# Performance work log

Measured on AMD Instinct MI355X. Metric: run time of the kernel, lower is better.

## Reference

```python
"""Hybrid bidirectional encoder trunk (2 layers) applied to two request groups with shared weights.

Layer 0 (even): macaron half-SwiGLU -> [Conformer conv module | Hyena-2 bidirectional long conv] as parallel
                channel groups (one combined input projection, one output projection) -> macaron half-SwiGLU.
Layer 1 (odd):  macaron half-SwiGLU -> windowed GQA (+-128 tokens, ALiBi, per-head sink logit) -> macaron half-SwiGLU.
Every sub-layer: RMSNorm pre-norm, adaLN shift/scale/gate from a per-sequence conditioning vector. Final RMSNorm.

Inputs:  x_prompt (BATCH, SEQ, D_MODEL), x_sample (DEC_BATCH, DEC_SEQ, D_MODEL),
         c_prompt (BATCH, D_MODEL), c_sample (DEC_BATCH, D_MODEL), weights.
Outputs: (y_prompt (BATCH, SEQ, D_MODEL), y_sample (DEC_BATCH, DEC_SEQ, D_MODEL)).
"""
import math
import jax, jax.numpy as jnp
from jax import lax
import numpy as np

D_MODEL = 1024
BATCH = 2
SEQ = 16384
DEPTH = 2
DEC_BATCH = 1
DEC_SEQ = 16384

N_EVEN = (DEPTH + 1) // 2
N_ODD = DEPTH // 2
N_SUB = 3
D_FF = 2816
EPS = 1e-6
D_A = D_MODEL // 2
CONV_W = 31
D_B = D_MODEL // 2
HY_ORDER = 2
HY_SHORT = 3
HY_EMB = 33
HY_BANDS = (HY_EMB - 1) // 2
HY_HIDDEN = 64
HY_FAST_PCT = 0.3
HY_SLOW_PCT = 1.5
HY_TARGET = 1e-2
D_AB_IN = 2 * D_A + (HY_ORDER + 1) * D_B
N_HEADS = 16
N_KV = 4
GROUP = N_HEADS // N_KV
HEAD_DIM = 64
WINDOW = 128
BLOCK = 128
NEG = -1e30


def rms_norm(x, g):
    xf = x.astype(jnp.float32)
    y = xf * lax.rsqrt(jnp.mean(xf * xf, axis=-1, keepdims=True) + EPS)
    return (y * g.astype(jnp.float32)).astype(x.dtype)


def layer_norm(x, g, b):
    xf = x.astype(jnp.float32)
    mu = jnp.mean(xf, axis=-1, keepdims=True)
    var = jnp.mean(jnp.square(xf - mu), axis=-1, keepdims=True)
    y = (xf - mu) * lax.rsqrt(var + EPS)
    return (y * g.astype(jnp.float32) + b.astype(jnp.float32)).astype(x.dtype)


def modulate(h, shift, scale):
    return h * (1 + scale[:, None, :]) + shift[:, None, :]


def swiglu(h, w_in, w_out):
    g, u = jnp.split(h @ w_in, 2, axis=-1)
    return (jax.nn.silu(g) * u) @ w_out


def depthwise_conv(x, w, b):
    pad = w.shape[0] // 2
    y = lax.conv_general_dilated(
        x, w[:, None, :].astype(x.dtype), window_strides=(1,), padding=[(pad, pad)],
        dimension_numbers=("NWC", "WIO", "NWC"), feature_group_count=x.shape[-1])
    return y + b.astype(x.dtype)


def hyena_filters_freq(L, w1, b1, w2, b2, w3, freq):
    """Implicit two-sided filters for positions 0..L-1, returned as rfft over length 2L: (L+1, ORDER, D_B)."""
    f32 = jnp.float32
    t = jnp.linspace(0.0, 1.0, L, dtype=f32)
    w = 2.0 * math.pi * jnp.arange(L, dtype=f32) / L
    bands = jnp.linspace(1e-4, HY_BANDS - 1, HY_BANDS, dtype=f32)
    fw = w[:, None] * bands[None, :]
    feats = jnp.concatenate([t[:, None], jnp.cos(fw), -jnp.sin(fw)], axis=-1)
    fr = freq.astype(f32)
    h = jnp.sin(fr * (feats @ w1.astype(f32) + b1.astype(f32)))
    h = jnp.sin(fr * (h @ w2.astype(f32) + b2.astype(f32)))
    h = (h @ w3.astype(f32)).reshape(L, 2, HY_ORDER, D_B)
    max_decay = math.log(HY_TARGET) / HY_FAST_PCT
    min_decay = math.log(HY_TARGET) / HY_SLOW_PCT
    deltas = jnp.abs(jnp.linspace(min_decay, max_decay, D_B, dtype=f32))
    h = h * jnp.exp(-t[:, None] * deltas[None, :])[:, None, None, :]
    fwd, bwd = h[:, 0], h[:, 1]
    k = jnp.concatenate([fwd, jnp.zeros((1, HY_ORDER, D_B), f32), bwd[1:][::-1]], axis=0)
    k = k * lax.rsqrt(jnp.sum(k * k, axis=0, keepdims=True) + EPS)
    return jnp.fft.rfft(k, axis=0)


def fft_long_conv(z, k_f, skip):
    L = z.shape[1]
    zf = z.astype(jnp.float32)
    y = jnp.fft.irfft(jnp.fft.rfft(zf, n=2 * L, axis=1) * k_f[None], n=2 * L, axis=1)[:, :L]
    return (y + zf * skip.astype(jnp.float32)).astype(z.dtype)


def conv_hyena_mixer(h, w_in, conv_w, conv_b, ln_g, ln_b, short_w, short_b,
                     hw1, hb1, hw2, hb2, hw3, hfreq, hskip, w_out):
    L = h.shape[1]
    proj = h @ w_in
    a, bp = proj[..., :2 * D_A], proj[..., 2 * D_A:]
    a = jax.nn.glu(a, axis=-1)
    a = jax.nn.silu(layer_norm(depthwise_conv(a, conv_w, conv_b), ln_g, ln_b))
    bp = depthwise_conv(bp, short_w, short_b)
    v, x1, x2 = jnp.split(bp, 3, axis=-1)
    k_f = hyena_filters_freq(L, hw1, hb1, hw2, hb2, hw3, hfreq)
    z = x1 * fft_long_conv(v, k_f[:, 0], hskip[0])
    z = x2 * fft_long_conv(z, k_f[:, 1], hskip[1])
    return jnp.concatenate([a, z], axis=-1) @ w_out


def alibi_slopes():
    return np.asarray([2.0 ** (-8.0 * (i + 1) / N_HEADS) for i in range(N_HEADS)], np.float32)


def window_attention(h, w_qkv, sink, w_out):
    B, L, _ = h.shape
    nb = L // BLOCK
    qkv = h @ w_qkv
    nq, nk = N_HEADS * HEAD_DIM, N_KV * HEAD_DIM
    q = qkv[..., :nq].reshape(B, nb, BLOCK, N_KV, GROUP, HEAD_DIM)
    k = qkv[..., nq:nq + nk].reshape(B, L, N_KV, HEAD_DIM)
    v = qkv[..., nq + nk:].reshape(B, L, N_KV, HEAD_DIM)

    def band(t):
        tp = jnp.pad(t, ((0, 0), (BLOCK, BLOCK), (0, 0), (0, 0))).reshape(B, nb + 2, BLOCK, N_KV, HEAD_DIM)
        return jnp.concatenate([tp[:, :-2], tp[:, 1:-1], tp[:, 2:]], axis=2)

    kb, vb = band(k), band(v)
    s = jnp.einsum("bnqkgd,bnskd->bnkgqs", q, kb).astype(jnp.float32) * (HEAD_DIM ** -0.5)
    qi = np.arange(BLOCK)[:, None]
    kj = np.arange(3 * BLOCK)[None, :]
    dist = kj - BLOCK - qi
    kpos = (np.arange(nb)[:, None, None] - 1) * BLOCK + kj[None]
    valid = (np.abs(dist)[None] <= WINDOW) & (kpos >= 0) & (kpos < L)
    slopes = jnp.asarray(alibi_slopes()).reshape(N_KV, GROUP)
    bias = -slopes[:, :, None, None] * jnp.asarray(np.abs(dist), jnp.float32)[None, None]
    s = jnp.where(jnp.asarray(valid)[None, :, None, None], s + bias[None, None], NEG)
    snk = sink.astype(jnp.float32).reshape(N_KV, GROUP)[None, None, :, :, None]
    m = jnp.maximum(jnp.max(s, axis=-1), snk)
    p = jnp.exp(s - m[..., None])
    denom = jnp.sum(p, axis=-1) + jnp.exp(snk - m)
    o = jnp.einsum("bnkgqs,bnskd->bnqkgd", p, vb.astype(jnp.float32))
    o = o / jnp.moveaxis(denom, 4, 2)[..., None]
    return o.reshape(B, L, N_HEADS * HEAD_DIM).astype(h.dtype) @ w_out


def trunk(x, c, ada_w, ada_b, norm_g, ffn_w_in, ffn_w_out, final_g,
          ab_w_in, conv_w, conv_b, conv_ln_g, conv_ln_b, hy_short_w, hy_short_b,
          hy_w1, hy_b1, hy_w2, hy_b2, hy_w3, hy_freq, hy_skip, ab_w_out,
          attn_w_qkv, attn_sink, attn_w_out):
    cs = jax.nn.silu(c)
    for i in range(DEPTH):
        mod = cs @ ada_w[i] + ada_b[i]
        sh1, sc1, g1, sh2, sc2, g2, sh3, sc3, g3 = jnp.split(mod, 3 * N_SUB, axis=-1)
        h = modulate(rms_norm(x, norm_g[i, 0]), sh1, sc1)
        x = x + 0.5 * g1[:, None, :] * swiglu(h, ffn_w_in[i, 0], ffn_w_out[i, 0])
        h = modulate(rms_norm(x, norm_g[i, 1]), sh2, sc2)
        j = i // 2
        if i % 2 == 0:
            y = conv_hyena_mixer(h, ab_w_in[j], conv_w[j], conv_b[j], conv_ln_g[j], conv_ln_b[j],
                                 hy_short_w[j], hy_short_b[j], hy_w1[j], hy_b1[j], hy_w2[j], hy_b2[j],
                                 hy_w3[j], hy_freq[j], hy_skip[j], ab_w_out[j])
        else:
            y = window_attention(h, attn_w_qkv[j], attn_sink[j], attn_w_out[j])
        x = x + g2[:, None, :] * y
        h = modulate(rms_norm(x, norm_g[i, 2]), sh3, sc3)
        x = x + 0.5 * g3[:, None, :] * swiglu(h, ffn_w_in[i, 1], ffn_w_out[i, 1])
    return rms_norm(x, final_g)


def setup_inputs(seed: int = 0) -> dict:
    key = jax.random.key(seed)
    ks = iter(jax.random.split(key, 40))
    f32 = jnp.float32

    def nrm(shape, scale):
        return jax.random.normal(next(ks), shape, f32) * scale

    D = D_MODEL
    return {
        "x_prompt": nrm((BATCH, SEQ, D), 1.0),
        "x_sample": nrm((DEC_BATCH, DEC_SEQ, D), 1.0),
        "c_prompt": nrm((BATCH, D), 1.0),
        "c_sample": nrm((DEC_BATCH, D), 1.0),
        "ada_w": nrm((DEPTH, D, 3 * N_SUB * D), 0.02),
        "ada_b": nrm((DEPTH, 3 * N_SUB * D), 0.02),
        "norm_g": 1.0 + nrm((DEPTH, N_SUB, D), 0.05),
        "ffn_w_in": nrm((DEPTH, 2, D, 2 * D_FF), D ** -0.5),
        "ffn_w_out": nrm((DEPTH, 2, D_FF, D), D_FF ** -0.5),
        "final_g": 1.0 + nrm((D,), 0.05),
        "ab_w_in": nrm((N_EVEN, D, D_AB_IN), D ** -0.5),
        "conv_w": nrm((N_EVEN, CONV_W, D_A), CONV_W ** -0.5),
        "conv_b": nrm((N_EVEN, D_A), 0.02),
        "conv_ln_g": 1.0 + nrm((N_EVEN, D_A), 0.05),
        "conv_ln_b": nrm((N_EVEN, D_A), 0.02),
        "hy_short_w": nrm((N_EVEN, HY_SHORT, (HY_ORDER + 1) * D_B), HY_SHORT ** -0.5),
        "hy_short_b": nrm((N_EVEN, (HY_ORDER + 1) * D_B), 0.02),
        "hy_w1": nrm((N_EVEN, HY_EMB, HY_HIDDEN), HY_EMB ** -0.5),
        "hy_b1": nrm((N_EVEN, HY_HIDDEN), 0.1),
        "hy_w2": nrm((N_EVEN, HY_HIDDEN, HY_HIDDEN), HY_HIDDEN ** -0.5),
        "hy_b2": nrm((N_EVEN, HY_HIDDEN), 0.1),
        "hy_w3": nrm((N_EVEN, HY_HIDDEN, 2 * HY_ORDER * D_B), HY_HIDDEN ** -0.5),
        "hy_freq": 1.0 + nrm((N_EVEN, HY_HIDDEN), 0.1),
        "hy_skip": nrm((N_EVEN, HY_ORDER, D_B), 0.1),
        "ab_w_out": nrm((N_EVEN, D_A + D_B, D), (D_A + D_B) ** -0.5),
        "attn_w_qkv": nrm((N_ODD, D, (N_HEADS + 2 * N_KV) * HEAD_DIM), D ** -0.5),
        "attn_sink": nrm((N_ODD, N_HEADS), 0.5),
        "attn_w_out": nrm((N_ODD, N_HEADS * HEAD_DIM, D), (N_HEADS * HEAD_DIM) ** -0.5),
    }


def reference(x_prompt, x_sample, c_prompt, c_sample, ada_w, ada_b, norm_g, ffn_w_in, ffn_w_out,
              final_g, ab_w_in, conv_w, conv_b, conv_ln_g, conv_ln_b, hy_short_w, hy_short_b,
              hy_w1, hy_b1, hy_w2, hy_b2, hy_w3, hy_freq, hy_skip, ab_w_out,
              attn_w_qkv, attn_sink, attn_w_out):
    y_prompt = trunk(x_prompt, c_prompt, ada_w, ada_b, norm_g, ffn_w_in, ffn_w_out, final_g,
                     ab_w_in, conv_w, conv_b, conv_ln_g, conv_ln_b, hy_short_w, hy_short_b,
                     hy_w1, hy_b1, hy_w2, hy_b2, hy_w3, hy_freq, hy_skip, ab_w_out,
                     attn_w_qkv, attn_sink, attn_w_out)
    y_sample = trunk(x_sample, c_sample, ada_w, ada_b, norm_g, ffn_w_in, ffn_w_out, final_g,
                     ab_w_in, conv_w, conv_b, conv_ln_g, conv_ln_b, hy_short_w, hy_short_b,
                     hy_w1, hy_b1, hy_w2, hy_b2, hy_w3, hy_freq, hy_skip, ab_w_out,
                     attn_w_qkv, attn_sink, attn_w_out)
    return (y_prompt, y_sample)
```

## Files before the change

kernel.hip:

```cpp
#include <hip/hip_runtime.h>
#include <hip/hip_cooperative_groups.h>
#include <cstdio>
namespace cg = cooperative_groups;

#ifndef PM
#define PM 0xffff
#endif
#define EN(b) ((PM >> (b)) & 1)
#ifndef RM
#define RM 0
#endif
#define REP(b) for (int rep_ = 0; rep_ < 1 + ((RM >> (b)) & 1); ++rep_)
#ifndef N_LAUNCH_MODE
#define N_LAUNCH_MODE 1
#endif

#define LAS __attribute__((address_space(3)))
typedef unsigned short bf16_t;
typedef short bf16x8 __attribute__((ext_vector_type(8)));
typedef float f32x4 __attribute__((ext_vector_type(4)));
typedef float f32x16 __attribute__((ext_vector_type(16)));
typedef unsigned u32x4 __attribute__((ext_vector_type(4)));
typedef unsigned u32x2 __attribute__((ext_vector_type(2)));
typedef __bf16 bf16x2v __attribute__((ext_vector_type(2)));
// ... 275 lines not shown
#pragma unroll
                    for (int bj = 0; bj < 2; ++bj)
#pragma unroll
                        for (int n = 0; n < 2; ++n)
#pragma unroll
                            for (int j = 0; j < 4; ++j)
                                ObT[((size_t)(seq * 1536 + c0 + bj * 128 + 4 * n + j) << 14) + nn] = f2bf(acc[ai][bj][m][n][j]);
                }
        }
    }
};
template <bool SRC_F32> struct EpiResid {
    static constexpr bool PERM = true;
    const float* xs0; const float* xs1; const bf16_t* xbs; bf16_t* xbo; const float* gate; float scale;
    __device__ __forceinline__ void operator()(const f32x4 (&acc)[2][2][4][2], const pg8::Unit& u, int wr, int wc, int fr, int fq) const {
        const int row0 = u.pm * 256 + wr * 64 + fr, col0 = u.pn * 256 + wc * 32 + 8 * fq;
        const int seq = (u.pm * 256) >> 14;
        const float* gb = gate + seq * 9216 + col0;
        const float* sf = (seq < 2 ? xs0 + (size_t)row0 * 1024 : xs1 + (size_t)(row0 - 32768) * 1024) + col0;
        const size_t ob = (size_t)row0 * 1024 + col0;
#pragma unroll
        for (int bj = 0; bj < 2; ++bj) {
            const f32x4 g0 = *(const f32x4*)(gb + bj * 128) * scale, g1 = *(const f32x4*)(gb + bj * 128 + 4) * scale;
#pragma unroll
            for (int ai = 0; ai < 2; ++ai)
#pragma unroll
                for (int m = 0; m < 4; ++m) {
                    const size_t off = (size_t)(ai * 128 + m * 16) * 1024 + bj * 128;
                    f32x4 x0, x1;
                    if (SRC_F32) { x0 = *(const f32x4*)(sf + off); x1 = *(const f32x4*)(sf + off + 4); }
                    else { const u32x4 q = *(const u32x4*)(xbs + ob + off); x0 = (f32x4){bf_lo(q.x), bf_hi(q.x), bf_lo(q.y), bf_hi(q.y)}; x1 = (f32x4){bf_lo(q.z), bf_hi(q.z), bf_lo(q.w), bf_hi(q.w)}; }
                    const f32x4 y0 = x0 + g0 * acc[ai][bj][m][0], y1 = x1 + g1 * acc[ai][bj][m][1];
                    u32x4 w; w.x = pk_bf16(y0[0], y0[1]); w.y = pk_bf16(y0[2], y0[3]); w.z = pk_bf16(y1[0], y1[1]); w.w = pk_bf16(y1[2], y1[3]);
                    *(u32x4*)(xbo + ob + off) = w;
                }
        }
    }
};

__device__ void convert_weights(const Args& a, LAS float* tile) {
    const int tid = opaque_tid();
    unsigned char* ws = a.ws;
    for (int ti = blockIdx.x; ti < 9984; ti += gridDim.x) {
        const float* src; bf16_t* dst; int K, N, mode = 0, lt;
        if (ti < 5632) { const int mi = ti / 1408; lt = ti % 1408; src = a.in[7] + (size_t)mi * 1024 * 5632; dst = (bf16_t*)(ws + WS_WIN) + (size_t)mi * 5632 * 1024; K = 1024; N = 5632; mode = 1; }
        else if (ti < 8448) { const int mi = (ti - 5632) / 704; lt = (ti - 5632) % 704; src = a.in[8] + (size_t)mi * 2816 * 1024; dst = (bf16_t*)(ws + WS_WOUT) + (size_t)mi * 1024 * 2816; K = 2816; N = 1024; }
        else if (ti < 9088) { lt = ti - 8448; src = a.in[10]; dst = (bf16_t*)(ws + WS_WABIN); K = 1024; N = 2560; }
        else if (ti < 9344) { lt = ti - 9088; src = a.in[24]; dst = (bf16_t*)(ws + WS_WABOUT); K = 1024; N = 1024; }
        else if (ti < 9728) { lt = ti - 9344; src = a.in[25]; dst = (bf16_t*)(ws + WS_WQKV); K = 1024; N = 1536; }
        else { lt = ti - 9728; src = a.in[27]; dst = (bf16_t*)(ws + WS_WATTO); K = 1024; N = 1024; }
        const int nkt = K / 64;
        const int kt = lt % nkt, ntp = lt / nkt;
        const int k0 = kt * 64, np0 = ntp * 64;
        int n0 = np0;
        if (mode == 1) { const int pn = np0 >> 8, bj = (np0 >> 7) & 1, c0 = np0 & 127; n0 = bj * DFF + 128 * pn + c0; }
        __syncthreads();
#pragma unroll
        for (int i = 0; i < 8; ++i) { const int k = (tid >> 6) + 8 * i, n = tid & 63; tile[k * 65 + n] = src[(size_t)(k0 + k) * N + n0 + n]; }
        __syncthreads();
        const int nn = tid >> 3, kk = (tid & 7) * 8;
        float v[8];
#pragma unroll
        for (int j = 0; j < 8; ++j) v[j] = tile[(kk + j) * 65 + nn];
        u32x4 w; w.x = pk_bf16(v[0], v[1]); w.y = pk_bf16(v[2], v[3]); w.z = pk_bf16(v[4], v[5]); w.w = pk_bf16(v[6], v[7]);
        *(u32x4*)(dst + (size_t)(np0 + nn) * K + k0 + kk) = w;
    }
    __syncthreads();
}

__device__ void ada_phase(const Args& a, LAS float* lf) {
    const int tid = opaque_tid(), lane = tid & 63, w = tid >> 6;
    LAS float* cs = lf; LAS float* red = lf + 3072;
    float* mod = (float*)(a.ws + WS_MOD);
    __syncthreads();
    for (int i = tid; i < 3072; i += 512) { const int s = i >> 10, k = i & 1023; const float c = s < 2 ? a.in[2][s * 1024 + k] : a.in[3][k]; cs[i] = c * fsigmoid(c); }
    __syncthreads();
    for (int item = blockIdx.x; item < 288; item += gridDim.x) {
        const int layer = item / 144, cgp = item % 144, col = cgp * 64 + lane;
        const float* W = a.in[4] + (size_t)layer * 1024 * 9216 + col;
        float a0 = 0.f, a1 = 0.f, a2 = 0.f;
#pragma unroll 8
        for (int k = w * 128; k < w * 128 + 128; ++k) { const float wv = W[(size_t)k * 9216]; a0 += cs[k] * wv; a1 += cs[1024 + k] * wv; a2 += cs[2048 + k] * wv; }
        red[(w * 3 + 0) * 64 + lane] = a0; red[(w * 3 + 1) * 64 + lane] = a1; red[(w * 3 + 2) * 64 + lane] = a2;
        __syncthreads();
        if (tid < 192) { const int s = tid >> 6; float sum = 0.f;
#pragma unroll
            for (int ww = 0; ww < 8; ++ww) sum += red[(ww * 3 + s) * 64 + lane];
            mod[(size_t)(layer * 3 + s) * 9216 + cgp * 64 + lane] = sum + a.in[5][layer * 9216 + cgp * 64 + lane]; }
        __syncthreads();
    }
}

__device__ void filter_phase(const Args& a, LAS float* lf) {
    const int tid = opaque_tid();
    LAS float* feats = lf;
    LAS float* h1 = lf + 64 * 33;
    LAS float* h2T = h1 + 64 * 65;
    const float* w1 = a.in[17]; const float* b1 = a.in[18]; const float* w2 = a.in[19]; const float* b2 = a.in[20]; const float* w3 = a.in[21]; const float* fr = a.in[22];
    half_t* KT = (half_t*)(a.ws + WS_KT);
    for (int item = blockIdx.x; item < 256; item += gridDim.x) {
        const int p0 = item * 64;
        __syncthreads();
        for (int idx = tid; idx < 64 * 33; idx += 512) {
            const int pos = idx / 33, f = idx % 33, n = p0 + pos; float v;
            if (f == 0) v = (float)n / (float)(L - 1);
            else { const int b = (f - 1) & 15; const double band = 1e-4 + (double)b * ((15.0 - 1e-4) / 15.0); double rev = (double)n * band / (double)L; rev -= floor(rev);
                   v = (f <= 16) ? __builtin_amdgcn_cosf((float)rev) : -__builtin_amdgcn_sinf((float)rev); }
            feats[idx] = v;
        }
        __syncthreads();
        { const int pos = tid >> 3, j0 = (tid & 7) * 8; float acc[8];
// ... 37 lines not shown
                    for (int c = 0; c < 4; ++c) acc[p][c] += hv[p >> 2][p & 3] * wv[c];
            }
#pragma unroll
            for (int c = 0; c < 4; ++c) {
                const int ch = ch0 + c;
                const float delta = 3.0701134573253945f + (float)ch * (12.280453829301578f / 511.0f);
                half_t* dstp = KT + ((size_t)((ord * 512 + ch) * 2 + dir) << 14) + p0 + chunk * 16;
                unsigned pk[8];
#pragma unroll
                for (int p = 0; p < 16; p += 2) {
                    const float t0 = (float)(p0 + chunk * 16 + p) / (float)(L - 1), t1 = (float)(p0 + chunk * 16 + p + 1) / (float)(L - 1);
                    const half_t x0 = (half_t)(acc[p][c] * __expf(-t0 * delta)), x1 = (half_t)(acc[p + 1][c] * __expf(-t1 * delta));
                    pk[p >> 1] = (unsigned)__builtin_bit_cast(unsigned short, x0) | ((unsigned)__builtin_bit_cast(unsigned short, x1) << 16);
                }
                *(u32x4*)dstp = (u32x4){pk[0], pk[1], pk[2], pk[3]};
                *(u32x4*)(dstp + 8) = (u32x4){pk[4], pk[5], pk[6], pk[7]};
            }
        }
    }
    __syncthreads();
}

template <bool SRC_F32> __device__ void norm_phase(const float* xs0, const float* xs1, const bf16_t* xb, const float* g, const float* sh, const float* sc, bf16_t* h) {
    const int tid_ = opaque_tid(); const int lane = tid_ & 63, w = tid_ >> 6;
    f32x4 gg[2][2];
#pragma unroll
    for (int i = 0; i < 2; ++i) { gg[i][0] = *(const f32x4*)(g + i * 512 + lane * 8); gg[i][1] = *(const f32x4*)(g + i * 512 + lane * 8 + 4); }
    for (int row = blockIdx.x * 8 + w; row < T; row += gridDim.x * 8) {
        const int seq = row >> 14;
        f32x4 v[2][2]; float ss = 0.f;
        if (SRC_F32) {
            const float* xr = seq < 2 ? xs0 + (size_t)row * 1024 : xs1 + (size_t)(row - 32768) * 1024;
#pragma unroll
            for (int i = 0; i < 2; ++i) { v[i][0] = *(const f32x4*)(xr + i * 512 + lane * 8); v[i][1] = *(const f32x4*)(xr + i * 512 + lane * 8 + 4); }
        } else {
#pragma unroll
            for (int i = 0; i < 2; ++i) { const u32x4 q = *(const u32x4*)(xb + (size_t)row * 1024 + i * 512 + lane * 8);
                v[i][0] = (f32x4){bf_lo(q.x), bf_hi(q.x), bf_lo(q.y), bf_hi(q.y)}; v[i][1] = (f32x4){bf_lo(q.z), bf_hi(q.z), bf_lo(q.w), bf_hi(q.w)}; }
        }
#pragma unroll
        for (int i = 0; i < 2; ++i)
#pragma unroll
            for (int k = 0; k < 2; ++k) ss += v[i][k][0] * v[i][k][0] + v[i][k][1] * v[i][k][1] + v[i][k][2] * v[i][k][2] + v[i][k][3] * v[i][k][3];
#pragma unroll
        for (int o = 32; o > 0; o >>= 1) ss += __shfl_xor(ss, o);
        const float rstd = rsqrtf(ss * (1.0f / 1024.0f) + EPS);
#pragma unroll
        for (int i = 0; i < 2; ++i) {
            const int col = i * 512 + lane * 8;
            f32x4 y[2];
#pragma unroll
            for (int k = 0; k < 2; ++k) { const f32x4 s1 = *(const f32x4*)(sc + seq * 9216 + col + 4 * k), s0 = *(const f32x4*)(sh + seq * 9216 + col + 4 * k); y[k] = v[i][k] * rstd * gg[i][k] * (s1 + 1.0f) + s0; }
            u32x4 o; o.x = pk_bf16(y[0][0], y[0][1]); o.y = pk_bf16(y[0][2], y[0][3]); o.z = pk_bf16(y[1][0], y[1][1]); o.w = pk_bf16(y[1][2], y[1][3]);
            *(u32x4*)(h + (size_t)row * 1024 + col) = o;
        }
    }
}
__device__ void final_norm_phase(const bf16_t* xb, float* out, const float* g) {
    const int tid_ = opaque_tid(); const int lane = tid_ & 63, w = tid_ >> 6;
    f32x4 gg[2][2];
#pragma unroll
    for (int i = 0; i < 2; ++i) { gg[i][0] = *(const f32x4*)(g + i * 512 + lane * 8); gg[i][1] = *(const f32x4*)(g + i * 512 + lane * 8 + 4); }
    for (int row = blockIdx.x * 8 + w; row < T; row += gridDim.x * 8) {
        f32x4 v[2][2]; float ss = 0.f;
#pragma unroll
        for (int i = 0; i < 2; ++i) { const u32x4 q = *(const u32x4*)(xb + (size_t)row * 1024 + i * 512 + lane * 8);
            v[i][0] = (f32x4){bf_lo(q.x), bf_hi(q.x), bf_lo(q.y), bf_hi(q.y)}; v[i][1] = (f32x4){bf_lo(q.z), bf_hi(q.z), bf_lo(q.w), bf_hi(q.w)}; }
#pragma unroll
        for (int i = 0; i < 2; ++i)
#pragma unroll
            for (int k = 0; k < 2; ++k) ss += v[i][k][0] * v[i][k][0] + v[i][k][1] * v[i][k][1] + v[i][k][2] * v[i][k][2] + v[i][k][3] * v[i][k][3];
#pragma unroll
        for (int o = 32; o > 0; o >>= 1) ss += __shfl_xor(ss, o);
        const float rstd = rsqrtf(ss * (1.0f / 1024.0f) + EPS);
#pragma unroll
        for (int i = 0; i < 2; ++i)
#pragma unroll
            for (int k = 0; k < 2; ++k) *(f32x4*)(out + (size_t)row * 1024 + i * 512 + lane * 8 + 4 * k) = v[i][k] * rstd * gg[i][k];
    }
}

__device__ void conva_phase(const Args& a, const bf16_t* pa, bf16_t* cat, LAS unsigned char* lds) {
    const int tid = opaque_tid(), lane = tid & 63, w = tid >> 6;
    LAS bf16_t* glu = (LAS bf16_t*)lds;
    LAS float* stage = (LAS float*)(lds + 94 * 512 * 2);
    const float* cw = a.in[11]; const float* cb = a.in[12]; const float* lg = a.in[13]; const float* lb = a.in[14];
    float wt[31];
#pragma unroll
    for (int j = 0; j < 31; ++j) wt[j] = cw[j * 512 + tid];
    const float bias = cb[tid];
    float lgv[8], lbv[8];
#pragma unroll
    for (int i = 0; i < 8; ++i) { lgv[i] = lg[lane + 64 * i]; lbv[i] = lb[lane + 64 * i]; }
    for (int tile = blockIdx.x; tile < 768; tile += gridDim.x) {
        const int seq = tile >> 8, t0 = (tile & 255) * 64;
        __syncthreads();
        for (int idx = tid; idx < 94 * 64; idx += 512) {
            const int r = idx >> 6, cc = idx & 63, t = t0 - 15 + r;
            u32x4 res = (u32x4){0u, 0u, 0u, 0u};
            if (t >= 0 && t < L) {
                const bf16_t* rp = pa + (size_t)(seq * L + t) * 1024 + cc * 8;
                const u32x4 x1 = *(const u32x4*)rp, x2 = *(const u32x4*)(rp + 512);
#pragma unroll
                for (int q = 0; q < 4; ++q) res[q] = pk_bf16(bf_lo(x1[q]) * fsigmoid(bf_lo(x2[q])), bf_hi(x1[q]) * fsigmoid(bf_hi(x2[q])));
            }
            *(LAS u32x4*)(glu + r * 512 + cc * 8) = res;
        }
        __syncthreads();
        for (int chunk = 0; chunk < 8; ++chunk) {
            float o[8];
#pragma unroll
            for (int tt = 0; tt < 8; ++tt) o[tt] = bias;
#pragma unroll
            for (int i = 0; i < 38; ++i) {
                const float x = bf2f(glu[(chunk * 8 + i) * 512 + tid]);
#pragma unroll
                for (int tt = 0; tt < 8; ++tt) { const int j = i - tt; if (j >= 0 && j < 31) o[tt] += wt[j] * x; }
            }
#pragma unroll
            for (int tt = 0; tt < 8; ++tt) stage[tt * 512 + tid] = o[tt];
            __syncthreads();
            {
                float v[8]; float s = 0.f;
#pragma unroll
                for (int i = 0; i < 8; ++i) { v[i] = stage[w * 512 + lane + 64 * i]; s += v[i]; }
#pragma unroll
                for (int of = 32; of > 0; of >>= 1) s += __shfl_xor(s, of);
                const float mean = s * (1.0f / 512.0f);
                float q = 0.f;
// ... 259 lines not shown
                                } else {
                                    const f32x4 z0 = *(const f32x4*)zp, z1 = *(const f32x4*)(zp + 4);
                                    float z[8];
#pragma unroll
                                    for (int e = 0; e < 8; ++e) z[e] = gate[e] * ((q == 0 ? yre[e] : yim[e]) + (e < 4 ? z0[e & 3] : z1[e & 3]) * skp);
                                    u32x4 wv; wv.x = pk_bf16(z[0], z[1]); wv.y = pk_bf16(z[2], z[3]); wv.z = pk_bf16(z[4], z[5]); wv.w = pk_bf16(z[6], z[7]);
                                    if (!DRY) *(u32x4*)(pbT + ((size_t)(s * 1536 + ch) << 14) + n0) = wv;
                                }
                            }
                        }
                    }
                }
            }
            __syncthreads();
        }
    }
    __syncthreads();
}

__device__ void ztrans_phase(const bf16_t* pbT, bf16_t* cat, LAS unsigned char* lds) {
    const int tid = opaque_tid();
    LAS unsigned* tl = (LAS unsigned*)lds;
    LAS bf16_t* tb = (LAS bf16_t*)lds;
    for (int tile = blockIdx.x; tile < 6144; tile += gridDim.x) {
        const int tt0 = (tile & 255) * 64, ct = (tile >> 8) & 7, s = tile >> 11;
        __syncthreads();
        { const int cc = tid >> 3, tk = (tid & 7) * 8;
          const u32x4 v = *(const u32x4*)(pbT + ((size_t)(s * 1536 + ct * 64 + cc) << 14) + tt0 + tk);
#pragma unroll
          for (int q = 0; q < 4; ++q) tl[cc * 33 + (tk >> 1) + q] = v[q]; }
        __syncthreads();
        { const int tt = tid >> 3, cg8 = (tid & 7) * 8; bf16_t e[8];
#pragma unroll
          for (int i = 0; i < 8; ++i) e[i] = tb[(cg8 + i) * 66 + tt];
          u32x4 wv; wv.x = e[0] | ((unsigned)e[1] << 16); wv.y = e[2] | ((unsigned)e[3] << 16); wv.z = e[4] | ((unsigned)e[5] << 16); wv.w = e[6] | ((unsigned)e[7] << 16);
          *(u32x4*)(cat + (size_t)(s * L + tt0 + tt) * 1024 + 512 + ct * 64 + cg8) = wv; }
    }
    __syncthreads();
}

__device__ void attn_phase(const Args& a, const bf16_t* qkv, bf16_t* ao, LAS unsigned char* lds) {
    const int tid = opaque_tid(), lane = tid & 63, w = tid >> 6, l31 = lane & 31, hh = lane >> 5;
    LAS bf16_t* Ks = (LAS bf16_t*)lds;
    LAS bf16_t* VT = (LAS bf16_t*)(lds + 384 * 72 * 2);
    const float* sink = a.in[26];
    for (int item = blockIdx.x; item < 1536; item += gridDim.x) {
        const int kvh = item & 3, qb = (item >> 2) & 127, seq = item >> 9;
        const int kb0 = qb * 128 - 128;
        __syncthreads();
        for (int idx = tid; idx < 384 * 8; idx += 512) {
            const int key = idx % 384, dc = idx / 384, kpos = kb0 + key;
            u32x4 kv = (u32x4){0u, 0u, 0u, 0u}, vv = (u32x4){0u, 0u, 0u, 0u};
            if (kpos >= 0 && kpos < L) { const bf16_t* rp = qkv + (size_t)(seq * L + kpos) * 1536 + kvh * 64 + dc * 8; kv = *(const u32x4*)(rp + 1024); vv = *(const u32x4*)(rp + 1280); }
            *(LAS u32x4*)(Ks + key * 72 + dc * 8) = kv;
#pragma unroll
            for (int i = 0; i < 8; ++i) VT[(dc * 8 + i) * 392 + key] = (bf16_t)((vv[i >> 1] >> (16 * (i & 1))) & 0xffffu);
        }
        __syncthreads();
        for (int uu = 0; uu < 2; ++uu) {
            const int u = w + 8 * uu, g = u >> 2, qs = u & 3, h = kvh * 4 + g, q0 = qb * 128 + 32 * qs;
            bf16x8 qf[4];
            const bf16_t* qp = qkv + (size_t)(seq * L + q0 + l31) * 1536 + h * 64 + 8 * hh;
#pragma unroll
            for (int ks = 0; ks < 4; ++ks) qf[ks] = *(const bf16x8*)(qp + 16 * ks);
            const float slope = exp2f(-0.5f * (float)(h + 1));
            float m = sink[h], lsum = 1.0f;
            f32x16 O0, O1;
#pragma unroll
            for (int r = 0; r < 16; ++r) { O0[r] = 0.f; O1[r] = 0.f; }
#pragma unroll 1
            for (int kt = 0; kt < 9; ++kt) {
                const int kl0 = 32 * qs + 32 * kt;
                f32x16 S;
#pragma unroll
                for (int r = 0; r < 16; ++r) S[r] = 0.f;
#pragma unroll
                for (int ks = 0; ks < 4; ++ks) { const bf16x8 af = *(const LAS bf16x8*)(Ks + (kl0 + l31) * 72 + 16 * ks + 8 * hh); S = __builtin_amdgcn_mfma_f32_32x32x16_bf16(af, qf[ks], S, 0, 0, 0); }
                float p[16]; float mt = -1e30f;
#pragma unroll
                for (int r = 0; r < 16; ++r) {
                    const int i = 8 * (r >> 2) + 4 * hh + (r & 3);
                    const int dist = 32 * kt + i - l31 - 128, kpos = q0 - 128 + 32 * kt + i;
                    const int ad = dist < 0 ? -dist : dist;
                    const bool valid = (ad <= 128) && (kpos >= 0) && (kpos < L);
                    p[r] = valid ? (S[r] * 0.125f - slope * (float)ad) : -1e30f;
                    mt = fmaxf(mt, p[r]);
                }
                mt = fmaxf(mt, __shfl_xor(mt, 32));
                const float mnew = fmaxf(m, mt), alpha = __expf(m - mnew);
                float rs = 0.f;
#pragma unroll
                for (int r = 0; r < 16; ++r) { p[r] = __expf(p[r] - mnew); rs += p[r]; }
                rs += __shfl_xor(rs, 32);
                lsum = lsum * alpha + rs; m = mnew;
#pragma unroll
                for (int r = 0; r < 16; ++r) { O0[r] *= alpha; O1[r] *= alpha; }
#pragma unroll
                for (int kk = 0; kk < 2; ++kk) {
                    u32x4 pw; pw.x = pk_bf16(p[8 * kk], p[8 * kk + 1]); pw.y = pk_bf16(p[8 * kk + 2], p[8 * kk + 3]); pw.z = pk_bf16(p[8 * kk + 4], p[8 * kk + 5]); pw.w = pk_bf16(p[8 * kk + 6], p[8 * kk + 7]);
                    const bf16x8 pf = __builtin_bit_cast(bf16x8, pw);
#pragma unroll
                    for (int dt = 0; dt < 2; ++dt) {
                        const LAS bf16_t* vp = VT + (32 * dt + l31) * 392 + kl0 + 16 * kk + 4 * hh;
                        const u32x2 lo = *(const LAS u32x2*)vp, hi = *(const LAS u32x2*)(vp + 8);
                        const bf16x8 vf = __builtin_bit_cast(bf16x8, (u32x4){lo.x, lo.y, hi.x, hi.y});
                        if (dt == 0) O0 = __builtin_amdgcn_mfma_f32_32x32x16_bf16(vf, pf, O0, 0, 0, 0);
                        else O1 = __builtin_amdgcn_mfma_f32_32x32x16_bf16(vf, pf, O1, 0, 0, 0);
                    }
                }
            }
            const float inv = 1.0f / lsum;
            bf16_t* op = ao + (size_t)(seq * L + q0 + l31) * 1024 + h * 64 + 4 * hh;
#pragma unroll
            for (int b = 0; b < 4; ++b) {
                u32x2 o0; o0.x = pk_bf16(O0[4 * b] * inv, O0[4 * b + 1] * inv); o0.y = pk_bf16(O0[4 * b + 2] * inv, O0[4 * b + 3] * inv);
                u32x2 o1; o1.x = pk_bf16(O1[4 * b] * inv, O1[4 * b + 1] * inv); o1.y = pk_bf16(O1[4 * b + 2] * inv, O1[4 * b + 3] * inv);
                *(u32x2*)(op + 8 * b) = o0; *(u32x2*)(op + 32 + 8 * b) = o1;
            }
        }
// ... 102 lines not shown
```

Before: 5.471 ms.

## Batch global loads for latency hiding across phases and streamline attention softmax

Several memory-bound phases now issue all of their global loads before any compute or LDS stores: the residual epilogue, weight conversion (four tiles per pass), norm and final norm (2-4 rows per wave), GLU staging, the transpose (two tiles) and K/V staging. The goal is more memory-level parallelism and less exposed latency. The adaLN projection is split across k-slices within each wave and reduced with shuffles, giving more parallel work items. Attention softmax switches to exp2 with prescaled constants, skips masking on interior key tiles, and skips the rescale when the running max does not change. These add register pressure and extra LDS use in the batched phases.

```diff
diff --git a/kernel.hip b/kernel.hip
--- a/kernel.hip
+++ b/kernel.hip
@@ -321,15 +321,24 @@
 #pragma unroll
         for (int bj = 0; bj < 2; ++bj) {
             const f32x4 g0 = *(const f32x4*)(gb + bj * 128) * scale, g1 = *(const f32x4*)(gb + bj * 128 + 4) * scale;
+            f32x4 x0[2][4], x1[2][4]; u32x4 q[2][4];
 #pragma unroll
             for (int ai = 0; ai < 2; ++ai)
 #pragma unroll
                 for (int m = 0; m < 4; ++m) {
                     const size_t off = (size_t)(ai * 128 + m * 16) * 1024 + bj * 128;
-                    f32x4 x0, x1;
-                    if (SRC_F32) { x0 = *(const f32x4*)(sf + off); x1 = *(const f32x4*)(sf + off + 4); }
-                    else { const u32x4 q = *(const u32x4*)(xbs + ob + off); x0 = (f32x4){bf_lo(q.x), bf_hi(q.x), bf_lo(q.y), bf_hi(q.y)}; x1 = (f32x4){bf_lo(q.z), bf_hi(q.z), bf_lo(q.w), bf_hi(q.w)}; }
-                    const f32x4 y0 = x0 + g0 * acc[ai][bj][m][0], y1 = x1 + g1 * acc[ai][bj][m][1];
+                    if (SRC_F32) { x0[ai][m] = *(const f32x4*)(sf + off); x1[ai][m] = *(const f32x4*)(sf + off + 4); }
+                    else q[ai][m] = *(const u32x4*)(xbs + ob + off);
+                }
+#pragma unroll
+            for (int ai = 0; ai < 2; ++ai)
+#pragma unroll
+                for (int m = 0; m < 4; ++m) {
+                    const size_t off = (size_t)(ai * 128 + m * 16) * 1024 + bj * 128;
+                    f32x4 a0, a1;
+                    if (SRC_F32) { a0 = x0[ai][m]; a1 = x1[ai][m]; }
+                    else { const u32x4 t = q[ai][m]; a0 = (f32x4){bf_lo(t.x), bf_hi(t.x), bf_lo(t.y), bf_hi(t.y)}; a1 = (f32x4){bf_lo(t.z), bf_hi(t.z), bf_lo(t.w), bf_hi(t.w)}; }
+                    const f32x4 y0 = a0 + g0 * acc[ai][bj][m][0], y1 = a1 + g1 * acc[ai][bj][m][1];
                     u32x4 w; w.x = pk_bf16(y0[0], y0[1]); w.y = pk_bf16(y0[2], y0[3]); w.z = pk_bf16(y1[0], y1[1]); w.w = pk_bf16(y1[2], y1[3]);
                     *(u32x4*)(xbo + ob + off) = w;
                 }
@@ -337,32 +346,50 @@
     }
 };
 
+struct WTile { const float* src; bf16_t* dst; int K, N, k0, np0, n0; };
+__device__ __forceinline__ WTile wtile_desc(const Args& a, int ti) {
+    unsigned char* ws = a.ws;
+    WTile t; int mode = 0, lt;
+    if (ti < 5632) { const int mi = ti / 1408; lt = ti % 1408; t.src = a.in[7] + (size_t)mi * 1024 * 5632; t.dst = (bf16_t*)(ws + WS_WIN) + (size_t)mi * 5632 * 1024; t.K = 1024; t.N = 5632; mode = 1; }
+    else if (ti < 8448) { const int mi = (ti - 5632) / 704; lt = (ti - 5632) % 704; t.src = a.in[8] + (size_t)mi * 2816 * 1024; t.dst = (bf16_t*)(ws + WS_WOUT) + (size_t)mi * 1024 * 2816; t.K = 2816; t.N = 1024; }
+    else if (ti < 9088) { lt = ti - 8448; t.src = a.in[10]; t.dst = (bf16_t*)(ws + WS_WABIN); t.K = 1024; t.N = 2560; }
+    else if (ti < 9344) { lt = ti - 9088; t.src = a.in[24]; t.dst = (bf16_t*)(ws + WS_WABOUT); t.K = 1024; t.N = 1024; }
+    else if (ti < 9728) { lt = ti - 9344; t.src = a.in[25]; t.dst = (bf16_t*)(ws + WS_WQKV); t.K = 1024; t.N = 1536; }
+    else { lt = ti - 9728; t.src = a.in[27]; t.dst = (bf16_t*)(ws + WS_WATTO); t.K = 1024; t.N = 1024; }
+    const int nkt = t.K / 64;
+    const int kt = lt % nkt, ntp = lt / nkt;
+    t.k0 = kt * 64; t.np0 = ntp * 64; t.n0 = t.np0;
+    if (mode == 1) { const int pn = t.np0 >> 8, bj = (t.np0 >> 7) & 1, c0 = t.np0 & 127; t.n0 = bj * DFF + 128 * pn + c0; }
+    return t;
+}
 __device__ void convert_weights(const Args& a, LAS float* tile) {
     const int tid = opaque_tid();
-    unsigned char* ws = a.ws;
-    for (int ti = blockIdx.x; ti < 9984; ti += gridDim.x) {
-        const float* src; bf16_t* dst; int K, N, mode = 0, lt;
-        if (ti < 5632) { const int mi = ti / 1408; lt = ti % 1408; src = a.in[7] + (size_t)mi * 1024 * 5632; dst = (bf16_t*)(ws + WS_WIN) + (size_t)mi * 5632 * 1024; K = 1024; N = 5632; mode = 1; }
-        else if (ti < 8448) { const int mi = (ti - 5632) / 704; lt = (ti - 5632) % 704; src = a.in[8] + (size_t)mi * 2816 * 1024; dst = (bf16_t*)(ws + WS_WOUT) + (size_t)mi * 1024 * 2816; K = 2816; N = 1024; }
-        else if (ti < 9088) { lt = ti - 8448; src = a.in[10]; dst = (bf16_t*)(ws + WS_WABIN); K = 1024; N = 2560; }
-        else if (ti < 9344) { lt = ti - 9088; src = a.in[24]; dst = (bf16_t*)(ws + WS_WABOUT); K = 1024; N = 1024; }
-        else if (ti < 9728) { lt = ti - 9344; src = a.in[25]; dst = (bf16_t*)(ws + WS_WQKV); K = 1024; N = 1536; }
-        else { lt = ti - 9728; src = a.in[27]; dst = (bf16_t*)(ws + WS_WATTO); K = 1024; N = 1024; }
-        const int nkt = K / 64;
-        const int kt = lt % nkt, ntp = lt / nkt;
-        const int k0 = kt * 64, np0 = ntp * 64;
-        int n0 = np0;
-        if (mode == 1) { const int pn = np0 >> 8, bj = (np0 >> 7) & 1, c0 = np0 & 127; n0 = bj * DFF + 128 * pn + c0; }
-        __syncthreads();
-#pragma unroll
-        for (int i = 0; i < 8; ++i) { const int k = (tid >> 6) + 8 * i, n = tid & 63; tile[k * 65 + n] = src[(size_t)(k0 + k) * N + n0 + n]; }
-        __syncthreads();
-        const int nn = tid >> 3, kk = (tid & 7) * 8;
-        float v[8];
-#pragma unroll
-        for (int j = 0; j < 8; ++j) v[j] = tile[(kk + j) * 65 + nn];
-        u32x4 w; w.x = pk_bf16(v[0], v[1]); w.y = pk_bf16(v[2], v[3]); w.z = pk_bf16(v[4], v[5]); w.w = pk_bf16(v[6], v[7]);
-        *(u32x4*)(dst + (size_t)(np0 + nn) * K + k0 + kk) = w;
+    for (int base = blockIdx.x; base < 9984; base += 4 * gridDim.x) {
+        __syncthreads();
+        float v[4][8];
+#pragma unroll
+        for (int q = 0; q < 4; ++q) {
+            const int ti = base + q * gridDim.x;
+            if (ti < 9984) { const WTile t = wtile_desc(a, ti);
+#pragma unroll
+                for (int i = 0; i < 8; ++i) { const int k = (tid >> 6) + 8 * i, n = tid & 63; v[q][i] = t.src[(size_t)(t.k0 + k) * t.N + t.n0 + n]; } }
+        }
+#pragma unroll
+        for (int q = 0; q < 4; ++q)
+#pragma unroll
+            for (int i = 0; i < 8; ++i) { const int k = (tid >> 6) + 8 * i, n = tid & 63; tile[q * 4160 + k * 65 + n] = v[q][i]; }
+        __syncthreads();
+#pragma unroll
+        for (int q = 0; q < 4; ++q) {
+            const int ti = base + q * gridDim.x;
+            if (ti < 9984) { const WTile t = wtile_desc(a, ti);
+                const int nn = tid >> 3, kk = (tid & 7) * 8;
+                float x[8];
+#pragma unroll
+                for (int j = 0; j < 8; ++j) x[j] = tile[q * 4160 + (kk + j) * 65 + nn];
+                u32x4 w; w.x = pk_bf16(x[0], x[1]); w.y = pk_bf16(x[2], x[3]); w.z = pk_bf16(x[4], x[5]); w.w = pk_bf16(x[6], x[7]);
+                *(u32x4*)(t.dst + (size_t)(t.np0 + nn) * t.K + t.k0 + kk) = w; }
+        }
     }
     __syncthreads();
 }
@@ -374,18 +401,20 @@
     __syncthreads();
     for (int i = tid; i < 3072; i += 512) { const int s = i >> 10, k = i & 1023; const float c = s < 2 ? a.in[2][s * 1024 + k] : a.in[3][k]; cs[i] = c * fsigmoid(c); }
     __syncthreads();
-    for (int item = blockIdx.x; item < 288; item += gridDim.x) {
-        const int layer = item / 144, cgp = item % 144, col = cgp * 64 + lane;
+    for (int item = blockIdx.x; item < 1152; item += gridDim.x) {
+        const int layer = item / 576, cgp = item % 576, cl = lane & 15, ks = lane >> 4, col = cgp * 16 + cl;
         const float* W = a.in[4] + (size_t)layer * 1024 * 9216 + col;
+        const int kb = (w * 4 + ks) * 32;
         float a0 = 0.f, a1 = 0.f, a2 = 0.f;
-#pragma unroll 8
-        for (int k = w * 128; k < w * 128 + 128; ++k) { const float wv = W[(size_t)k * 9216]; a0 += cs[k] * wv; a1 += cs[1024 + k] * wv; a2 += cs[2048 + k] * wv; }
-        red[(w * 3 + 0) * 64 + lane] = a0; red[(w * 3 + 1) * 64 + lane] = a1; red[(w * 3 + 2) * 64 + lane] = a2;
-        __syncthreads();
-        if (tid < 192) { const int s = tid >> 6; float sum = 0.f;
-#pragma unroll
-            for (int ww = 0; ww < 8; ++ww) sum += red[(ww * 3 + s) * 64 + lane];
-            mod[(size_t)(layer * 3 + s) * 9216 + cgp * 64 + lane] = sum + a.in[5][layer * 9216 + cgp * 64 + lane]; }
+#pragma unroll 16
+        for (int k = kb; k < kb + 32; ++k) { const float wv = W[(size_t)k * 9216]; a0 += cs[k] * wv; a1 += cs[1024 + k] * wv; a2 += cs[2048 + k] * wv; }
+        a0 += __shfl_xor(a0, 16); a0 += __shfl_xor(a0, 32); a1 += __shfl_xor(a1, 16); a1 += __shfl_xor(a1, 32); a2 += __shfl_xor(a2, 16); a2 += __shfl_xor(a2, 32);
+        if (lane < 16) { red[(w * 3 + 0) * 16 + cl] = a0; red[(w * 3 + 1) * 16 + cl] = a1; red[(w * 3 + 2) * 16 + cl] = a2; }
+        __syncthreads();
+        if (tid < 48) { const int s = tid >> 4, c = tid & 15; float sum = 0.f;
+#pragma unroll
+            for (int ww = 0; ww < 8; ++ww) sum += red[(ww * 3 + s) * 16 + c];
+            mod[(size_t)(layer * 3 + s) * 9216 + cgp * 16 + c] = sum + a.in[5][layer * 9216 + cgp * 16 + c]; }
         __syncthreads();
     }
 }
@@ -469,61 +498,84 @@
 }
 
 template <bool SRC_F32> __device__ void norm_phase(const float* xs0, const float* xs1, const bf16_t* xb, const float* g, const float* sh, const float* sc, bf16_t* h) {
+    constexpr int NR = SRC_F32 ? 2 : 4;
     const int tid_ = opaque_tid(); const int lane = tid_ & 63, w = tid_ >> 6;
     f32x4 gg[2][2];
 #pragma unroll
     for (int i = 0; i < 2; ++i) { gg[i][0] = *(const f32x4*)(g + i * 512 + lane * 8); gg[i][1] = *(const f32x4*)(g + i * 512 + lane * 8 + 4); }
-    for (int row = blockIdx.x * 8 + w; row < T; row += gridDim.x * 8) {
-        const int seq = row >> 14;
-        f32x4 v[2][2]; float ss = 0.f;
-        if (SRC_F32) {
-            const float* xr = seq < 2 ? xs0 + (size_t)row * 1024 : xs1 + (size_t)(row - 32768) * 1024;
-#pragma unroll
-            for (int i = 0; i < 2; ++i) { v[i][0] = *(const f32x4*)(xr + i * 512 + lane * 8); v[i][1] = *(const f32x4*)(xr + i * 512 + lane * 8 + 4); }
-        } else {
-#pragma unroll
-            for (int i = 0; i < 2; ++i) { const u32x4 q = *(const u32x4*)(xb + (size_t)row * 1024 + i * 512 + lane * 8);
-                v[i][0] = (f32x4){bf_lo(q.x), bf_hi(q.x), bf_lo(q.y), bf_hi(q.y)}; v[i][1] = (f32x4){bf_lo(q.z), bf_hi(q.z), bf_lo(q.w), bf_hi(q.w)}; }
-        }
+    for (int rb = (blockIdx.x * 8 + w) * NR; rb < T; rb += gridDim.x * 8 * NR) {
+        const int seq = rb >> 14;
+        f32x4 v[NR][2][2]; u32x4 q[NR][2];
+#pragma unroll
+        for (int r = 0; r < NR; ++r) {
+            const int row = rb + r;
+            if (SRC_F32) {
+                const float* xr = seq < 2 ? xs0 + (size_t)row * 1024 : xs1 + (size_t)(row - 32768) * 1024;
+#pragma unroll
+                for (int i = 0; i < 2; ++i) { v[r][i][0] = *(const f32x4*)(xr + i * 512 + lane * 8); v[r][i][1] = *(const f32x4*)(xr + i * 512 + lane * 8 + 4); }
+            } else {
+#pragma unroll
+                for (int i = 0; i < 2; ++i) q[r][i] = *(const u32x4*)(xb + (size_t)row * 1024 + i * 512 + lane * 8);
+            }
+        }
+        f32x4 s1[2][2], s0[2][2];
 #pragma unroll
         for (int i = 0; i < 2; ++i)
 #pragma unroll
-            for (int k = 0; k < 2; ++k) ss += v[i][k][0] * v[i][k][0] + v[i][k][1] * v[i][k][1] + v[i][k][2] * v[i][k][2] + v[i][k][3] * v[i][k][3];
-#pragma unroll
-        for (int o = 32; o > 0; o >>= 1) ss += __shfl_xor(ss, o);
-        const float rstd = rsqrtf(ss * (1.0f / 1024.0f) + EPS);
-#pragma unroll
-        for (int i = 0; i < 2; ++i) {
-            const int col = i * 512 + lane * 8;
-            f32x4 y[2];
-#pragma unroll
-            for (int k = 0; k < 2; ++k) { const f32x4 s1 = *(const f32x4*)(sc + seq * 9216 + col + 4 * k), s0 = *(const f32x4*)(sh + seq * 9216 + col + 4 * k); y[k] = v[i][k] * rstd * gg[i][k] * (s1 + 1.0f) + s0; }
-            u32x4 o; o.x = pk_bf16(y[0][0], y[0][1]); o.y = pk_bf16(y[0][2], y[0][3]); o.z = pk_bf16(y[1][0], y[1][1]); o.w = pk_bf16(y[1][2], y[1][3]);
-            *(u32x4*)(h + (size_t)row * 1024 + col) = o;
+            for (int k = 0; k < 2; ++k) { s1[i][k] = *(const f32x4*)(sc + seq * 9216 + i * 512 + lane * 8 + 4 * k) + 1.0f; s0[i][k] = *(const f32x4*)(sh + seq * 9216 + i * 512 + lane * 8 + 4 * k); }
+#pragma unroll
+        for (int r = 0; r < NR; ++r) {
+            const int row = rb + r;
+            if (!SRC_F32) {
+#pragma unroll
+                for (int i = 0; i < 2; ++i) { const u32x4 t = q[r][i]; v[r][i][0] = (f32x4){bf_lo(t.x), bf_hi(t.x), bf_lo(t.y), bf_hi(t.y)}; v[r][i][1] = (f32x4){bf_lo(t.z), bf_hi(t.z), bf_lo(t.w), bf_hi(t.w)}; }
+            }
+            float ss = 0.f;
+#pragma unroll
+            for (int i = 0; i < 2; ++i)
+#pragma unroll
+                for (int k = 0; k < 2; ++k) ss += v[r][i][k][0] * v[r][i][k][0] + v[r][i][k][1] * v[r][i][k][1] + v[r][i][k][2] * v[r][i][k][2] + v[r][i][k][3] * v[r][i][k][3];
+#pragma unroll
+            for (int o = 32; o > 0; o >>= 1) ss += __shfl_xor(ss, o);
+            const float rstd = rsqrtf(ss * (1.0f / 1024.0f) + EPS);
+#pragma unroll
+            for (int i = 0; i < 2; ++i) {
+                const f32x4 y0 = v[r][i][0] * rstd * gg[i][0] * s1[i][0] + s0[i][0], y1 = v[r][i][1] * rstd * gg[i][1] * s1[i][1] + s0[i][1];
+                u32x4 o; o.x = pk_bf16(y0[0], y0[1]); o.y = pk_bf16(y0[2], y0[3]); o.z = pk_bf16(y1[0], y1[1]); o.w = pk_bf16(y1[2], y1[3]);
+                *(u32x4*)(h + (size_t)row * 1024 + i * 512 + lane * 8) = o;
+            }
         }
     }
 }
 __device__ void final_norm_phase(const bf16_t* xb, float* out, const float* g) {
+    constexpr int NR = 4;
     const int tid_ = opaque_tid(); const int lane = tid_ & 63, w = tid_ >> 6;
     f32x4 gg[2][2];
 #pragma unroll
     for (int i = 0; i < 2; ++i) { gg[i][0] = *(const f32x4*)(g + i * 512 + lane * 8); gg[i][1] = *(const f32x4*)(g + i * 512 + lane * 8 + 4); }
-    for (int row = blockIdx.x * 8 + w; row < T; row += gridDim.x * 8) {
-        f32x4 v[2][2]; float ss = 0.f;
-#pragma unroll
-        for (int i = 0; i < 2; ++i) { const u32x4 q = *(const u32x4*)(xb + (size_t)row * 1024 + i * 512 + lane * 8);
-            v[i][0] = (f32x4){bf_lo(q.x), bf_hi(q.x), bf_lo(q.y), bf_hi(q.y)}; v[i][1] = (f32x4){bf_lo(q.z), bf_hi(q.z), bf_lo(q.w), bf_hi(q.w)}; }
-#pragma unroll
-        for (int i = 0; i < 2; ++i)
-#pragma unroll
-            for (int k = 0; k < 2; ++k) ss += v[i][k][0] * v[i][k][0] + v[i][k][1] * v[i][k][1] + v[i][k][2] * v[i][k][2] + v[i][k][3] * v[i][k][3];
-#pragma unroll
-        for (int o = 32; o > 0; o >>= 1) ss += __shfl_xor(ss, o);
-        const float rstd = rsqrtf(ss * (1.0f / 1024.0f) + EPS);
-#pragma unroll
-        for (int i = 0; i < 2; ++i)
-#pragma unroll
-            for (int k = 0; k < 2; ++k) *(f32x4*)(out + (size_t)row * 1024 + i * 512 + lane * 8 + 4 * k) = v[i][k] * rstd * gg[i][k];
+    for (int rb = (blockIdx.x * 8 + w) * NR; rb < T; rb += gridDim.x * 8 * NR) {
+        u32x4 q[NR][2];
+#pragma unroll
+        for (int r = 0; r < NR; ++r)
+#pragma unroll
+            for (int i = 0; i < 2; ++i) q[r][i] = *(const u32x4*)(xb + (size_t)(rb + r) * 1024 + i * 512 + lane * 8);
+#pragma unroll
+        for (int r = 0; r < NR; ++r) {
+            f32x4 v[2][2]; float ss = 0.f;
+#pragma unroll
+            for (int i = 0; i < 2; ++i) { const u32x4 t = q[r][i]; v[i][0] = (f32x4){bf_lo(t.x), bf_hi(t.x), bf_lo(t.y), bf_hi(t.y)}; v[i][1] = (f32x4){bf_lo(t.z), bf_hi(t.z), bf_lo(t.w), bf_hi(t.w)}; }
+#pragma unroll
+            for (int i = 0; i < 2; ++i)
+#pragma unroll
+                for (int k = 0; k < 2; ++k) ss += v[i][k][0] * v[i][k][0] + v[i][k][1] * v[i][k][1] + v[i][k][2] * v[i][k][2] + v[i][k][3] * v[i][k][3];
+#pragma unroll
+            for (int o = 32; o > 0; o >>= 1) ss += __shfl_xor(ss, o);
+            const float rstd = rsqrtf(ss * (1.0f / 1024.0f) + EPS);
+#pragma unroll
+            for (int i = 0; i < 2; ++i)
+#pragma unroll
+                for (int k = 0; k < 2; ++k) *(f32x4*)(out + (size_t)(rb + r) * 1024 + i * 512 + lane * 8 + 4 * k) = v[i][k] * rstd * gg[i][k];
+        }
     }
 }
 
@@ -542,16 +594,23 @@
     for (int tile = blockIdx.x; tile < 768; tile += gridDim.x) {
         const int seq = tile >> 8, t0 = (tile & 255) * 64;
         __syncthreads();
-        for (int idx = tid; idx < 94 * 64; idx += 512) {
-            const int r = idx >> 6, cc = idx & 63, t = t0 - 15 + r;
-            u32x4 res = (u32x4){0u, 0u, 0u, 0u};
-            if (t >= 0 && t < L) {
-                const bf16_t* rp = pa + (size_t)(seq * L + t) * 1024 + cc * 8;
-                const u32x4 x1 = *(const u32x4*)rp, x2 = *(const u32x4*)(rp + 512);
-#pragma unroll
-                for (int q = 0; q < 4; ++q) res[q] = pk_bf16(bf_lo(x1[q]) * fsigmoid(bf_lo(x2[q])), bf_hi(x1[q]) * fsigmoid(bf_hi(x2[q])));
-            }
-            *(LAS u32x4*)(glu + r * 512 + cc * 8) = res;
+#pragma unroll 1
+        for (int ib = 0; ib < 3; ++ib) {
+            u32x4 x1[4], x2[4];
+#pragma unroll
+            for (int k = 0; k < 4; ++k) {
+                const int idx = tid + 512 * (4 * ib + k); const int r = idx >> 6, cc = idx & 63, t = t0 - 15 + r;
+                x1[k] = (u32x4){0u, 0u, 0u, 0u}; x2[k] = x1[k];
+                if (idx < 94 * 64 && t >= 0 && t < L) { const bf16_t* rp = pa + (size_t)(seq * L + t) * 1024 + cc * 8; x1[k] = *(const u32x4*)rp; x2[k] = *(const u32x4*)(rp + 512); }
+            }
+#pragma unroll
+            for (int k = 0; k < 4; ++k) {
+                const int idx = tid + 512 * (4 * ib + k); const int r = idx >> 6, cc = idx & 63;
+                u32x4 res;
+#pragma unroll
+                for (int q = 0; q < 4; ++q) res[q] = pk_bf16(bf_lo(x1[k][q]) * fsigmoid(bf_lo(x2[k][q])), bf_hi(x1[k][q]) * fsigmoid(bf_hi(x2[k][q])));
+                if (idx < 94 * 64) *(LAS u32x4*)(glu + r * 512 + cc * 8) = res;
+            }
         }
         __syncthreads();
         for (int chunk = 0; chunk < 8; ++chunk) {
@@ -857,19 +916,24 @@
     const int tid = opaque_tid();
     LAS unsigned* tl = (LAS unsigned*)lds;
     LAS bf16_t* tb = (LAS bf16_t*)lds;
-    for (int tile = blockIdx.x; tile < 6144; tile += gridDim.x) {
-        const int tt0 = (tile & 255) * 64, ct = (tile >> 8) & 7, s = tile >> 11;
-        __syncthreads();
-        { const int cc = tid >> 3, tk = (tid & 7) * 8;
-          const u32x4 v = *(const u32x4*)(pbT + ((size_t)(s * 1536 + ct * 64 + cc) << 14) + tt0 + tk);
-#pragma unroll
-          for (int q = 0; q < 4; ++q) tl[cc * 33 + (tk >> 1) + q] = v[q]; }
-        __syncthreads();
-        { const int tt = tid >> 3, cg8 = (tid & 7) * 8; bf16_t e[8];
-#pragma unroll
-          for (int i = 0; i < 8; ++i) e[i] = tb[(cg8 + i) * 66 + tt];
-          u32x4 wv; wv.x = e[0] | ((unsigned)e[1] << 16); wv.y = e[2] | ((unsigned)e[3] << 16); wv.z = e[4] | ((unsigned)e[5] << 16); wv.w = e[6] | ((unsigned)e[7] << 16);
-          *(u32x4*)(cat + (size_t)(s * L + tt0 + tt) * 1024 + 512 + ct * 64 + cg8) = wv; }
+    for (int tile0 = blockIdx.x * 2; tile0 < 6144; tile0 += gridDim.x * 2) {
+        __syncthreads();
+        u32x4 v[2];
+#pragma unroll
+        for (int k = 0; k < 2; ++k) { const int tile = tile0 + k; const int tt0 = (tile & 255) * 64, ct = (tile >> 8) & 7, s = tile >> 11; const int cc = tid >> 3, tk = (tid & 7) * 8;
+            v[k] = *(const u32x4*)(pbT + ((size_t)(s * 1536 + ct * 64 + cc) << 14) + tt0 + tk); }
+#pragma unroll
+        for (int k = 0; k < 2; ++k) { const int cc = tid >> 3, tk = (tid & 7) * 8;
+#pragma unroll
+            for (int q = 0; q < 4; ++q) tl[k * 2112 + cc * 33 + (tk >> 1) + q] = v[k][q]; }
+        __syncthreads();
+#pragma unroll
+        for (int k = 0; k < 2; ++k) { const int tile = tile0 + k; const int tt0 = (tile & 255) * 64, ct = (tile >> 8) & 7, s = tile >> 11;
+            const int tt = tid >> 3, cg8 = (tid & 7) * 8; bf16_t e[8];
+#pragma unroll
+            for (int i = 0; i < 8; ++i) e[i] = tb[k * 4224 + (cg8 + i) * 66 + tt];
+            u32x4 wv; wv.x = e[0] | ((unsigned)e[1] << 16); wv.y = e[2] | ((unsigned)e[3] << 16); wv.z = e[4] | ((unsigned)e[5] << 16); wv.w = e[6] | ((unsigned)e[7] << 16);
+            *(u32x4*)(cat + (size_t)(s * L + tt0 + tt) * 1024 + 512 + ct * 64 + cg8) = wv; }
     }
     __syncthreads();
 }
@@ -883,13 +947,22 @@
         const int kvh = item & 3, qb = (item >> 2) & 127, seq = item >> 9;
         const int kb0 = qb * 128 - 128;
         __syncthreads();
-        for (int idx = tid; idx < 384 * 8; idx += 512) {
-            const int key = idx % 384, dc = idx / 384, kpos = kb0 + key;
-            u32x4 kv = (u32x4){0u, 0u, 0u, 0u}, vv = (u32x4){0u, 0u, 0u, 0u};
-            if (kpos >= 0 && kpos < L) { const bf16_t* rp = qkv + (size_t)(seq * L + kpos) * 1536 + kvh * 64 + dc * 8; kv = *(const u32x4*)(rp + 1024); vv = *(const u32x4*)(rp + 1280); }
-            *(LAS u32x4*)(Ks + key * 72 + dc * 8) = kv;
-#pragma unroll
-            for (int i = 0; i < 8; ++i) VT[(dc * 8 + i) * 392 + key] = (bf16_t)((vv[i >> 1] >> (16 * (i & 1))) & 0xffffu);
+#pragma unroll 1
+        for (int ib = 0; ib < 2; ++ib) {
+            u32x4 kv[3], vv[3];
+#pragma unroll
+            for (int k = 0; k < 3; ++k) {
+                const int idx = tid + 512 * (3 * ib + k); const int key = idx % 384, dc = idx / 384, kpos = kb0 + key;
+                kv[k] = (u32x4){0u, 0u, 0u, 0u}; vv[k] = kv[k];
+                if (kpos >= 0 && kpos < L) { const bf16_t* rp = qkv + (size_t)(seq * L + kpos) * 1536 + kvh * 64 + dc * 8; kv[k] = *(const u32x4*)(rp + 1024); vv[k] = *(const u32x4*)(rp + 1280); }
+            }
+#pragma unroll
+            for (int k = 0; k < 3; ++k) {
+                const int idx = tid + 512 * (3 * ib + k); const int key = idx % 384, dc = idx / 384;
+                *(LAS u32x4*)(Ks + key * 72 + dc * 8) = kv[k];
+#pragma unroll
+                for (int i = 0; i < 8; ++i) VT[(dc * 8 + i) * 392 + key] = (bf16_t)((vv[k][i >> 1] >> (16 * (i & 1))) & 0xffffu);
+            }
         }
         __syncthreads();
         for (int uu = 0; uu < 2; ++uu) {
@@ -898,8 +971,10 @@
             const bf16_t* qp = qkv + (size_t)(seq * L + q0 + l31) * 1536 + h * 64 + 8 * hh;
 #pragma unroll
             for (int ks = 0; ks < 4; ++ks) qf[ks] = *(const bf16x8*)(qp + 16 * ks);
-            const float slope = exp2f(-0.5f * (float)(h + 1));
-            float m = sink[h], lsum = 1.0f;
+            const float LOG2E = 1.4426950408889634f;
+            const float c1 = 0.125f * LOG2E, slope2 = exp2f(-0.5f * (float)(h + 1)) * LOG2E;
+            float m = sink[h] * LOG2E, lsum = 1.0f;
+            const bool edge = (qb == 0) || (qb == 127);
             f32x16 O0, O1;
 #pragma unroll
             for (int r = 0; r < 16; ++r) { O0[r] = 0.f; O1[r] = 0.f; }
@@ -912,24 +987,39 @@
 #pragma unroll
                 for (int ks = 0; ks < 4; ++ks) { const bf16x8 af = *(const LAS bf16x8*)(Ks + (kl0 + l31) * 72 + 16 * ks + 8 * hh); S = __builtin_amdgcn_mfma_f32_32x32x16_bf16(af, qf[ks], S, 0, 0, 0); }
                 float p[16]; float mt = -1e30f;
-#pragma unroll
-                for (int r = 0; r < 16; ++r) {
-                    const int i = 8 * (r >> 2) + 4 * hh + (r & 3);
-                    const int dist = 32 * kt + i - l31 - 128, kpos = q0 - 128 + 32 * kt + i;
-                    const int ad = dist < 0 ? -dist : dist;
-                    const bool valid = (ad <= 128) && (kpos >= 0) && (kpos < L);
-                    p[r] = valid ? (S[r] * 0.125f - slope * (float)ad) : -1e30f;
-                    mt = fmaxf(mt, p[r]);
+                const float dbase = (float)(32 * kt - 128 + 4 * hh - l31);
+                if (kt == 0 || kt == 8 || edge) {
+#pragma unroll
+                    for (int r = 0; r < 16; ++r) {
+                        const int i = 8 * (r >> 2) + 4 * hh + (r & 3);
+                        const int kpos = q0 - 128 + 32 * kt + i;
+                        const float ad = __builtin_fabsf(dbase + (float)(8 * (r >> 2) + (r & 3)));
+                        const bool valid = (ad <= 128.0f) && (kpos >= 0) && (kpos < L);
+                        p[r] = valid ? (S[r] * c1 - slope2 * ad) : -1e30f;
+                        mt = fmaxf(mt, p[r]);
+                    }
+                } else {
+#pragma unroll
+                    for (int r = 0; r < 16; ++r) {
+                        const float ad = __builtin_fabsf(dbase + (float)(8 * (r >> 2) + (r & 3)));
+                        p[r] = S[r] * c1 - slope2 * ad;
+                        mt = fmaxf(mt, p[r]);
+                    }
                 }
                 mt = fmaxf(mt, __shfl_xor(mt, 32));
-                const float mnew = fmaxf(m, mt), alpha = __expf(m - mnew);
+                const float mnew = fmaxf(m, mt);
+                if (__builtin_amdgcn_ballot_w64(mnew != m) != 0ull) {
+                    const float alpha = __builtin_amdgcn_exp2f(m - mnew);
+                    lsum *= alpha;
+#pragma unroll
+                    for (int r = 0; r < 16; ++r) { O0[r] *= alpha; O1[r] *= alpha; }
+                    m = mnew;
+                }
                 float rs = 0.f;
 #pragma unroll
-                for (int r = 0; r < 16; ++r) { p[r] = __expf(p[r] - mnew); rs += p[r]; }
+                for (int r = 0; r < 16; ++r) { p[r] = __builtin_amdgcn_exp2f(p[r] - m); rs += p[r]; }
                 rs += __shfl_xor(rs, 32);
-                lsum = lsum * alpha + rs; m = mnew;
-#pragma unroll
-                for (int r = 0; r < 16; ++r) { O0[r] *= alpha; O1[r] *= alpha; }
+                lsum += rs;
 #pragma unroll
                 for (int kk = 0; kk < 2; ++kk) {
                     u32x4 pw; pw.x = pk_bf16(p[8 * kk], p[8 * kk + 1]); pw.y = pk_bf16(p[8 * kk + 2], p[8 * kk + 3]); pw.z = pk_bf16(p[8 * kk + 4], p[8 * kk + 5]); pw.w = pk_bf16(p[8 * kk + 6], p[8 * kk + 7]);
```

New measurement: 5.292 ms. -3.3%, faster.
